# Kernel optimization log

Hardware: AMD Instinct MI355X
Metric: run time of the kernel (lower is better)

Reference implementation:

```python
import jax, jax.numpy as jnp
from jax import lax
import numpy as np

D_MODEL = 1024
BATCH = 4
SEQ = 4096
DEPTH = 4

N_MIXERS = 3
N_LAYERS_A = (DEPTH + 2) // 3
N_LAYERS_B = (DEPTH + 1) // 3
N_LAYERS_C = DEPTH // 3

EPS = 1e-6
NEG = -1e30
FORCE = 1e30
D_FF = 2816
FFN_RESID = 0.5
MOBA_HEADS = 16
MOBA_HEAD_DIM = D_MODEL // MOBA_HEADS
MOBA_BLOCK = 256
MOBA_TOPK = 3
MOBA_Q_CHUNK = 32
LRU_WIDTH = D_MODEL
LRU_BLOCKS = 4
LRU_BLOCK_W = LRU_WIDTH // LRU_BLOCKS
CONV_WIDTH = 4
LRU_C = 8.0
NSA_HEADS = 16
NSA_KV_GROUPS = 4
NSA_HEAD_DIM = 64
NSA_HPG = NSA_HEADS // NSA_KV_GROUPS
NSA_CMP_BLOCK = 32
NSA_CMP_STRIDE = 16
NSA_SEL_BLOCK = 64
NSA_TOPN = 16
NSA_LOCAL_BLOCKS = 2
NSA_WINDOW = 512
NSA_CMP_HIDDEN = 256
NSA_Q_CHUNK = 64
NSA_N_BRANCH = 3
NSA_KV_W = NSA_KV_GROUPS * NSA_HEAD_DIM
NSA_IN_WIDTH = NSA_HEADS * NSA_HEAD_DIM + 6 * NSA_KV_W + NSA_N_BRANCH * NSA_HEADS


F32 = jnp.float32


def rms_norm(x, g):
    xf = x.astype(F32)
    y = xf * lax.rsqrt(jnp.mean(xf * xf, axis=-1, keepdims=True) + EPS)
    return (y * g.astype(F32)).astype(x.dtype)


def swiglu_ffn(x, w_in, w_out):
    gate, up = jnp.split(x @ w_in, 2, axis=-1)
    return (jax.nn.silu(gate) * up) @ w_out


def moba_mixer(x, w_in, q_gain, k_gain, w_out):
    B, S, _ = x.shape
    H, hd, BS, Qc = MOBA_HEADS, MOBA_HEAD_DIM, MOBA_BLOCK, MOBA_Q_CHUNK
    nb = -(-S // BS)
    s_pad = nb * BS
    n_sel = min(MOBA_TOPK, nb)
    scale = hd ** -0.5
    q, k, v = jnp.split(x @ w_in, 3, axis=-1)
    q = rms_norm(q.reshape(B, S, H, hd), q_gain)
    k = rms_norm(k.reshape(B, S, H, hd), k_gain)
    v = v.reshape(B, S, H, hd)
    pad = ((0, 0), (0, s_pad - S), (0, 0), (0, 0))
    k_blk = jnp.pad(k, pad).reshape(B, nb, BS, H, hd).transpose(0, 3, 1, 2, 4)
    v_blk = jnp.pad(v, pad).reshape(B, nb, BS, H, hd).transpose(0, 3, 1, 2, 4)
    k_mean = jnp.mean(k_blk.astype(F32), axis=3).astype(k.dtype)
    n_chunks = S // Qc
    q_chunks = q.reshape(B, n_chunks, Qc, H, hd).transpose(1, 0, 3, 2, 4)
    b_ix = jnp.arange(B)[:, None, None, None]
    h_ix = jnp.arange(H)[None, :, None, None]
    blk_ids = jnp.arange(nb)

    def attend_chunk(args):
        ci, qc = args
        t0 = ci * Qc
        own = t0 // BS
        pos = t0 + jnp.arange(Qc)
        gate = jnp.einsum('bhqd,bhnd->bhqn', qc, k_mean, preferred_element_type=F32)
        gate = jnp.where(blk_ids < own, gate, NEG)
        _, sel = lax.top_k(gate, n_sel)
        sel_ok = sel < own
        k_sel = k_blk[b_ix, h_ix, sel]
        v_sel = v_blk[b_ix, h_ix, sel]
        k_own = lax.dynamic_index_in_dim(k_blk, own, axis=2, keepdims=False)
        v_own = lax.dynamic_index_in_dim(v_blk, own, axis=2, keepdims=False)
        s_own = jnp.einsum('bhqd,bhkd->bhqk', qc, k_own, preferred_element_type=F32) * scale
        own_mask = (own * BS + jnp.arange(BS))[None, :] <= pos[:, None]
        s_own = jnp.where(own_mask, s_own, NEG)
        s_sel = jnp.einsum('bhqd,bhqnkd->bhqnk', qc, k_sel, preferred_element_type=F32) * scale
        s_sel = jnp.where(sel_ok[..., None], s_sel, NEG).reshape(B, H, Qc, n_sel * BS)
        p = jax.nn.softmax(jnp.concatenate([s_own, s_sel], axis=-1), axis=-1).astype(v_blk.dtype)
        p_own = p[..., :BS]
        p_sel = p[..., BS:].reshape(B, H, Qc, n_sel, BS)
        return (jnp.einsum('bhqk,bhkd->bhqd', p_own, v_own)
                + jnp.einsum('bhqnk,bhqnkd->bhqd', p_sel, v_sel))

    o = lax.map(attend_chunk, (jnp.arange(n_chunks), q_chunks))
    o = o.transpose(1, 0, 3, 2, 4).reshape(B, S, H * hd)
    return o @ w_out


def _linear_recurrence(c1, c2):
    a1, b1 = c1
    a2, b2 = c2
    return a1 * a2, a2 * b1 + b2


def rglru_mixer(x, w_in, conv_w, conv_b, wa, ba, wx, bx, lam, w_out):
    B, S, _ = x.shape
    xb, yb = jnp.split(x @ w_in, 2, axis=-1)
    y = jax.nn.gelu(yb)
    xc = lax.conv_general_dilated(xb, conv_w, window_strides=(1,), padding=[(CONV_WIDTH - 1, 0)],
                                  dimension_numbers=('NWC', 'WIO', 'NWC'),
                                  feature_group_count=LRU_WIDTH) + conv_b
    xblk = xc.reshape(B, S, LRU_BLOCKS, LRU_BLOCK_W)
    r = jax.nn.sigmoid(jnp.einsum('bsnc,ncd->bsnd', xblk, wa).reshape(B, S, LRU_WIDTH) + ba).astype(F32)
    i = jax.nn.sigmoid(jnp.einsum('bsnc,ncd->bsnd', xblk, wx).reshape(B, S, LRU_WIDTH) + bx).astype(F32)
    log_a = -LRU_C * r * jax.nn.softplus(-lam.astype(F32))
    a = jnp.exp(log_a)
    mult = jnp.sqrt(-jnp.expm1(2.0 * log_a))
    mult = jnp.where((jnp.arange(S) == 0)[None, :, None], 1.0, mult)
    b = mult * i * xc.astype(F32)
    _, h = lax.associative_scan(_linear_recurrence, (a, b), axis=1)
    return (h.astype(x.dtype) * y) @ w_out


def nsa_mixer(x, w_in, gate_b, q_gain, kc_gain, ks_gain, kw_gain, pos_k, pos_v,
              ck_w1, ck_w2, cv_w1, cv_w2, w_out):
    B, S, _ = x.shape
    H, G, hpg, hd = NSA_HEADS, NSA_KV_GROUPS, NSA_HPG, NSA_HEAD_DIM
    l, d, ls, W, Qc = NSA_CMP_BLOCK, NSA_CMP_STRIDE, NSA_SEL_BLOCK, NSA_WINDOW, NSA_Q_CHUNK
    scale = hd ** -0.5
    n_cmp = (S - l) // d + 1
    n_slc = S // ls
    n_top = min(NSA_TOPN, n_slc)
    splits = [int(v) for v in np.cumsum([H * hd] + [NSA_KV_W] * 6)]
    q, kc, vc, ks, vs, kw, vw, g = jnp.split(x @ w_in, splits, axis=-1)
    q = rms_norm(q.reshape(B, S, G, hpg, hd), q_gain)
    gates = jax.nn.sigmoid(g + gate_b).reshape(B, S, G, hpg, NSA_N_BRANCH)
    cmp_idx = (jnp.arange(n_cmp) * d)[:, None] + jnp.arange(l)[None, :]

    def compress(t, pos_emb, w1, w2):
        blk = t.reshape(B, S, G, hd)[:, cmp_idx] + pos_emb[None, None, :, None, :]
        blk = blk.transpose(0, 1, 3, 2, 4).reshape(B, n_cmp, G, l * hd)
        return jax.nn.gelu(blk @ w1) @ w2

    k_cmp = rms_norm(compress(kc, pos_k, ck_w1, ck_w2), kc_gain)
    v_cmp = compress(vc, pos_v, cv_w1, cv_w2)
    cmp_end = jnp.arange(n_cmp) * d + l - 1
    c_start = jnp.arange(n_cmp) * d
    s_start = jnp.arange(n_slc) * ls
    overlap = ((c_start[:, None] < s_start[None, :] + ls)
               & (c_start[:, None] + l > s_start[None, :])).astype(F32)
    ks_blk = rms_norm(ks.reshape(B, S, G, hd), ks_gain).reshape(B, n_slc, ls, G, hd).transpose(0, 3, 1, 2, 4)
    vs_blk = vs.reshape(B, n_slc, ls, G, hd).transpose(0, 3, 1, 2, 4)
    wpad = ((0, 0), (W, 0), (0, 0), (0, 0))
    kw_pad = jnp.pad(rms_norm(kw.reshape(B, S, G, hd), kw_gain), wpad)
    vw_pad = jnp.pad(vw.reshape(B, S, G, hd), wpad)
    n_chunks = S // Qc
    q_chunks = q.reshape(B, n_chunks, Qc, G, hpg, hd).transpose(1, 0, 2, 3, 4, 5)
    g_chunks = gates.reshape(B, n_chunks, Qc, G, hpg, NSA_N_BRANCH).transpose(1, 0, 2, 3, 4, 5)
    b_ix = jnp.arange(B)[:, None, None, None]
    g_ix = jnp.arange(G)[None, :, None, None]
    blk_j = jnp.arange(n_slc)

    def attend_chunk(args):
        ci, qc, gc = args
        t0 = ci * Qc
        pos = t0 + jnp.arange(Qc)
        s_c = jnp.einsum('bqghd,bngd->bghqn', qc, k_cmp, preferred_element_type=F32) * scale
        m_c = cmp_end[None, :] <= pos[:, None]
        p_c = jnp.where(m_c, jax.nn.softmax(jnp.where(m_c, s_c, NEG), axis=-1), 0.0)
        o_c = jnp.einsum('bghqn,bngd->bqghd', p_c.astype(v_cmp.dtype), v_cmp)
        imp = jnp.einsum('bghqn,nj->bgqj', p_c, overlap)
        cur = (pos // ls)[:, None]
        forced = (blk_j[None, :] == 0) | ((cur - blk_j[None, :] >= 0) & (cur - blk_j[None, :] < NSA_LOCAL_BLOCKS))
        valid = (blk_j * ls)[None, :] <= pos[:, None]
        imp = jnp.where(valid, jnp.where(forced, FORCE, imp), NEG)
        _, sel = lax.top_k(imp, n_top)
        k_sel = ks_blk[b_ix, g_ix, sel]
        v_sel = vs_blk[b_ix, g_ix, sel]
        kpos = sel[..., None] * ls + jnp.arange(ls)
        m_s = (kpos <= pos[None, None, :, None, None])[:, :, None]
        s_s = jnp.einsum('bqghd,bgqnkd->bghqnk', qc, k_sel, preferred_element_type=F32) * scale
        s_s = jnp.where(m_s, s_s, NEG).reshape(B, G, hpg, Qc, n_top * ls)
        p_s = jax.nn.softmax(s_s, axis=-1).reshape(B, G, hpg, Qc, n_top, ls).astype(v_sel.dtype)
        o_s = jnp.einsum('bghqnk,bgqnkd->bqghd', p_s, v_sel)
        k_w = lax.dynamic_slice_in_dim(kw_pad, t0, W + Qc, axis=1)
        v_w = lax.dynamic_slice_in_dim(vw_pad, t0, W + Qc, axis=1)
        wpos = t0 - W + jnp.arange(W + Qc)
        m_w = ((wpos[None, :] <= pos[:, None]) & (wpos[None, :] > pos[:, None] - W) & (wpos[None, :] >= 0))
        s_w = jnp.einsum('bqghd,bkgd->bghqk', qc, k_w, preferred_element_type=F32) * scale
        p_w = jax.nn.softmax(jnp.where(m_w, s_w, NEG), axis=-1).astype(v_w.dtype)
        o_w = jnp.einsum('bghqk,bkgd->bqghd', p_w, v_w)
        return gc[..., 0:1] * o_c + gc[..., 1:2] * o_s + gc[..., 2:3] * o_w

    o = lax.map(attend_chunk, (jnp.arange(n_chunks), q_chunks, g_chunks))
    o = o.transpose(1, 0, 2, 3, 4, 5).reshape(B, S, H * hd)
    return o @ w_out


def _normal(k, shape, scale):
    return jax.random.normal(k, shape, F32) * scale


def setup_inputs(seed: int = 0) -> dict:
    key = jax.random.key(seed)
    ks = iter(jax.random.split(key, 40))
    D, F = D_MODEL, D_FF
    nA, nB, nC = N_LAYERS_A, N_LAYERS_B, N_LAYERS_C
    Wd, hdA, hdC = LRU_WIDTH, MOBA_HEAD_DIM, NSA_HEAD_DIM
    a0 = jax.random.uniform(next(ks), (nB, Wd), F32, minval=0.9, maxval=0.999)
    s = a0 ** (1.0 / LRU_C)
    return {
        "x": _normal(next(ks), (BATCH, SEQ, D), 1.0),
# ... rest of the reference not shown
```

## Files before the change

### kernel.hip

```cpp
#include <hip/hip_runtime.h>
#include <hip/hip_cooperative_groups.h>
#include <stdint.h>
#include <cstdio>
namespace cg = cooperative_groups;

typedef unsigned short u16;
typedef short bf16x8 __attribute__((ext_vector_type(8)));
typedef short s16x4 __attribute__((ext_vector_type(4)));
typedef float f32x4 __attribute__((ext_vector_type(4)));
typedef float f32x16 __attribute__((ext_vector_type(16)));
#define DI __device__ __forceinline__

constexpr int T_ = 16384, S_ = 4096, D_ = 1024, F_ = 2816;
constexpr float EPS_ = 1e-6f;
constexpr float LOG2E = 1.4426950408889634f;

#ifndef PROBE_DUP
#define PROBE_DUP 0
#endif
#ifndef MEGA
#define MEGA 1
#endif

constexpr size_t MB = 1024 * 1024;
// ... 85 lines not shown
    conv_job(p.in[18], nullptr, 1024, 1024, 1024, 1024, 0, nullptr, WT + W_MOUT, shm, vbid, vnb);
    conv_job(p.in[13], p.in[15], 256, 256, 2048, 2048, 2, nullptr, WT + W_EXT, shm, vbid, vnb);
  } else {
    conv_job(p.in[19], nullptr, 2608, 1024, 2816, 2608, 0, ng + 1024, WT + W_MIN, shm, vbid, vnb);
    conv_job(p.in[31], nullptr, 1024, 1024, 1024, 1024, 0, nullptr, WT + W_MOUT, shm, vbid, vnb);
    conv_job(p.in[27], nullptr, 256, 2048, 256, 256, 0, nullptr, WT + W_EXT, shm, vbid, vnb);
    conv_job(p.in[29], nullptr, 256, 2048, 256, 256, 0, nullptr, WT + W_EXT + 256 * 2048, shm, vbid, vnb);
  }
}
DI void convert_on_idle(const Params& p, int L, char* shm, int ntiles, int mask) {
  const int nb = (int)gridDim.x, bid = (int)blockIdx.x;
  const int rem = __builtin_amdgcn_readfirstlane(ntiles % nb);
  if (rem == 0) convert_layer(p, L, shm, bid, nb, mask);
  else if (bid >= rem) convert_layer(p, L, shm, bid - rem, nb - rem, mask);
}

constexpr int STG_LD = 260;
constexpr int BM = 256, BK = 64, HALF = 128, NXCD = 8, WGM = 8, HT = HALF * BK, SHM_B = 8 * HT * 2;

DI int lds_byte(int r, int c) {
  int st = (r >> 4) * 2 + (c >> 5), rr = r & 15, cc = c & 31, ob = rr * 64 + cc * 2;
  return st * 1024 + (ob ^ (((ob >> 9) & 1) << 5));
}
DI void stage_rc(int b, int& R, int& C) {
  int st = b / 1024, sb = b % 1024, swz = sb ^ (((sb >> 9) & 1) << 5);
  R = (st >> 1) * 16 + swz / 64; C = (st & 1) * 32 + (swz % 64) / 2;
}

DI void glds16(const void* sbase, unsigned voff, unsigned lds_addr) {
  unsigned keep;
  asm volatile("s_mov_b32 %0, m0\n\ts_mov_b32 m0, %3\n\ts_nop 0\n\tglobal_load_lds_dwordx4 %1, %2\n\ts_mov_b32 m0, %0"
               : "=&s"(keep) : "v"(voff), "s"(sbase), "s"(lds_addr) : "memory");
}
struct GemmArgs { const u16* A; int lda; const u16* Bt; int ldb; int M, N, K; int a_pn_shift; int b_pm_shift; int splitk; };

template <class Epi>
DI void gemm_phase(const GemmArgs& g, const Epi& epi, char* shmc) {
  u16* shm = (u16*)shmc;
  const int tid_ = tidx();
  const int lda = g.lda, ldb = g.ldb, K = g.K;
#define SA(b, h) (shm + ((b)*4 + (h)) * HT)
#define SB(b, h) (shm + ((b)*4 + 2 + (h)) * HT)
#define STAGE(P, BASE, LD, br, kt)                                                                                  \
  do {                                                                                                              \
    const u16* _ub = (BASE) + ((long)(br) * (LD) + (long)(kt)*BK);                                                  \
    const unsigned _la = lds0 + (unsigned)((char*)(P) - shmc);     \
    glds16(_ub, so_##LD[0], _la);                                                                                   \
    glds16(_ub, so_##LD[1], _la + 8192u);                                                                           \
  } while (0)
#define LDA(dst, b, h)                                                                                              \
  for (int m = 0; m < 4; ++m) for (int k = 0; k < 2; ++k)                                                           \
    dst[m][k] = *reinterpret_cast<const bf16x8*>((char*)SA(b, h) + lds_byte(wr * 64 + m * 16 + fr, k * 32 + fq * 8))
#define LDB(dst, b, h)                                                                                              \
  for (int n = 0; n < 2; ++n) for (int k = 0; k < 2; ++k)                                                           \
    dst[n][k] = *reinterpret_cast<const bf16x8*>((char*)SB(b, h) + lds_byte(wc * 32 + n * 16 + fr, k * 32 + fq * 8))
#define MMA(ai, bj, At_, Bt_)                                                                                       \
  do {                                                                                                              \
    __builtin_amdgcn_s_setprio(1);                                                                                  \
    for (int m = 0; m < 4; ++m) for (int n = 0; n < 2; ++n) for (int k = 0; k < 2; ++k)                             \
      acc[ai][bj][m][n] = __builtin_amdgcn_mfma_f32_16x16x32_bf16(Bt_[n][k], At_[m][k], acc[ai][bj][m][n], 0, 0, 0); \
    __builtin_amdgcn_s_setprio(0);                                                                                  \
  } while (0)
#define WAIT_V(n) asm volatile("s_waitcnt vmcnt(" #n ")" ::: "memory")
#define WAIT_L(n) asm volatile("s_waitcnt lgkmcnt(" #n ")" ::: "memory")
#define BAR __builtin_amdgcn_s_barrier()
#define SCHED __builtin_amdgcn_sched_barrier(0)

  const int nM = g.M / BM, nN = g.N / BM, nwg = nM * nN;
  const int wid = tid_ >> 6, lane = tid_ & 63, wr = wid >> 2, wc = wid & 3, fr = lane & 15, fq = lane >> 4;
  int nt = K / BK;
  asm volatile("" : "+s"(nt));
  const unsigned lds0 = (unsigned)__builtin_amdgcn_readfirstlane((int)((unsigned)(size_t)(__attribute__((address_space(3))) char*)shmc + (unsigned)(tid_ & ~63) * 16u));
  unsigned so_lda[2], so_ldb[2];
  for (int _i = 0; _i < 2; ++_i) { int _r, _c; stage_rc(tid_ * 16 + _i * 8192, _r, _c); so_lda[_i] = (unsigned)(_r * lda + _c) * 2u; so_ldb[_i] = (unsigned)(_r * ldb + _c) * 2u; }
#define TILE_COORDS(tile_, pm_, pn_)                                                                               \
  do {                                                                                                              \
    int wgid = (tile_);                                                                                             \
    { int q = nwg / NXCD, r = nwg % NXCD, xcd = wgid % NXCD, off = wgid / NXCD; wgid = (xcd < r ? xcd * (q + 1) : r * (q + 1) + (xcd - r) * q) + off; } \
    int nig = WGM * nN, gid = wgid / nig, fm = gid * WGM, gsz = min(nM - fm, WGM);                                  \
    pm_ = fm + ((wgid % nig) % gsz); pn_ = (wgid % nig) / gsz;                                                      \
  } while (0)
#define FIRST_STAGES(pm_, pn_)                                                                                      \
  do {                                                                                                              \
    const u16* A_ = g.A + (g.a_pn_shift >= 0 ? (size_t)((pn_) >> g.a_pn_shift) * K : 0);                            \
    const u16* Bt_ = g.Bt + (g.b_pm_shift >= 0 ? (size_t)((pm_) >> g.b_pm_shift) * ((size_t)g.N * K) : 0) + (g.splitk ? (size_t)(pn_) * K : 0); \
    const int bcB_ = g.splitk ? 0 : (pn_)*BM;                                                                        \
    STAGE(SB(0, 0), Bt_, ldb, bcB_, 0); STAGE(SA(0, 0), A_, lda, (pm_)*BM, 0);                                      \
    STAGE(SB(0, 1), Bt_, ldb, bcB_ + HALF, 0); STAGE(SA(0, 1), A_, lda, (pm_)*BM + HALF, 0);                        \
  } while (0)
  const int gstep = gdim();
  int tile = bidx(), pm = 0, pn = 0;
  if (tile < nwg) { TILE_COORDS(tile, pm, pn); FIRST_STAGES(pm, pn); }
  while (tile < nwg) {
    const int brow = pm * BM, bcol = pn * BM;
    const u16* __restrict__ A = g.A + (g.a_pn_shift >= 0 ? (size_t)(pn >> g.a_pn_shift) * K : 0);
    const u16* __restrict__ Bt = g.Bt + (g.b_pm_shift >= 0 ? (size_t)(pm >> g.b_pm_shift) * ((size_t)g.N * K) : 0) + (g.splitk ? (size_t)pn * K : 0);
    const int bcolB = g.splitk ? 0 : bcol;
    f32x4 acc[2][2][4][2] = {};
    bf16x8 At[4][2], B0[2][2], B1[2][2];
    if (wr == 1) BAR;
    WAIT_V(4); BAR;
    STAGE(SB(1, 0), Bt, ldb, bcolB, 1); STAGE(SA(1, 0), A, lda, brow, 1); STAGE(SB(1, 1), Bt, ldb, bcolB + HALF, 1);
    WAIT_V(6); BAR;
    for (int t = 0; t < nt - 2; t += 2) {
      LDB(B0, 0, 0); SCHED; LDA(At, 0, 0); STAGE(SA(1, 1), A, lda, brow + HALF, t + 1);
      WAIT_L(8); BAR; WAIT_L(0); MMA(0, 0, At, B0); BAR; SCHED;
      LDB(B1, 0, 1); STAGE(SB(0, 0), Bt, ldb, bcolB, t + 2);
      BAR; WAIT_L(0); MMA(0, 1, At, B1); BAR;
      LDA(At, 0, 1); STAGE(SA(0, 0), A, lda, brow, t + 2);
      BAR; WAIT_L(0); MMA(1, 0, At, B0); BAR; SCHED;
      STAGE(SB(0, 1), Bt, ldb, bcolB + HALF, t + 2);
      WAIT_V(6); BAR; MMA(1, 1, At, B1); BAR;
      LDB(B0, 1, 0); SCHED; LDA(At, 1, 0); STAGE(SA(0, 1), A, lda, brow + HALF, t + 2);
      WAIT_L(8); BAR; WAIT_L(0); MMA(0, 0, At, B0); BAR; SCHED;
      LDB(B1, 1, 1); STAGE(SB(1, 0), Bt, ldb, bcolB, t + 3);
      BAR; WAIT_L(0); MMA(0, 1, At, B1); BAR;
      LDA(At, 1, 1); STAGE(SA(1, 0), A, lda, brow, t + 3);
      BAR; WAIT_L(0); MMA(1, 0, At, B0); BAR; SCHED;
      STAGE(SB(1, 1), Bt, ldb, bcolB + HALF, t + 3);
      WAIT_V(6); BAR; MMA(1, 1, At, B1); BAR;
    }
    { LDB(B0, 0, 0); LDA(At, 0, 0); STAGE(SA(1, 1), A, lda, brow + HALF, nt - 1);
      BAR; WAIT_L(0); MMA(0, 0, At, B0); BAR;
      LDB(B1, 0, 1); BAR; WAIT_L(0); MMA(0, 1, At, B1); BAR;
      LDA(At, 0, 1); WAIT_V(4); BAR; WAIT_L(0); MMA(1, 0, At, B0); MMA(1, 1, At, B1); BAR; }
    { LDB(B0, 1, 0); LDA(At, 1, 0); WAIT_V(2); BAR; WAIT_L(0); MMA(0, 0, At, B0); BAR;
      LDB(B1, 1, 1); WAIT_V(0); BAR; WAIT_L(0); MMA(0, 1, At, B1); BAR;
      LDA(At, 1, 1); BAR; WAIT_L(0); MMA(1, 0, At, B0); MMA(1, 1, At, B1); BAR; }
    if (wr == 0) BAR;
    const int ntile = tile + gstep; int npm = 0, npn = 0;
    if (ntile < nwg) { TILE_COORDS(ntile, npm, npn); FIRST_STAGES(npm, npn); }
    {
      int t2 = threadIdx.x;
      asm volatile("" : "+v"(t2));
      const int wid2 = t2 >> 6, lane2 = t2 & 63, wr2 = wid2 >> 2, wc2 = wid2 & 3, fr2 = lane2 & 15, fq2 = lane2 >> 4;
      if constexpr (Epi::REGMODE) {
        epi.reg(acc, shmc + 65536, brow, pn, t2);
      } else {
      float* stg = (float*)(shmc + 65536);
      typename Epi::Pre pre[2];
      epi.pre(pre[0], brow, pn, wid2, lane2);
#pragma unroll
      for (int q = 0; q < 4; ++q) {
        if (q > 0) __syncthreads();
        if (wr2 == (q & 1)) {
#pragma unroll
          for (int m = 0; m < 4; ++m)
#pragma unroll
            for (int bj = 0; bj < 2; ++bj)
#pragma unroll
              for (int n = 0; n < 2; ++n)
                *(f32x4*)(stg + (m * 16 + fr2) * STG_LD + bj * 128 + wc2 * 32 + n * 16 + fq2 * 4) = acc[q >> 1][bj][m][n];
// ... 134 lines not shown
          const float r2 = rsqrtf(ss * (1.f / 64.f) + EPS_);
#pragma unroll
          for (int j = 0; j < 8; ++j) { v[j] = v[j] * r2 * gn[j]; cs[j] += v[j]; }
          uint4 o4; o4.x = pack2(v[0], v[1]); o4.y = pack2(v[2], v[3]); o4.z = pack2(v[4], v[5]); o4.w = pack2(v[6], v[7]);
          *(uint4*)(KN + (size_t)(brow + ai * 128 + row) * 1024 + (pn - 4) * 256 + seg * 8) = o4;
        }
#pragma unroll
        for (int j = 0; j < 8; ++j) cs[j] += __shfl_xor(cs[j], 32);
        if (lane < 32) {
#pragma unroll
          for (int j = 0; j < 8; ++j) red[wid * 256 + seg * 8 + j] = cs[j];
        }
        __syncthreads();
        if (t2 < 256) { float sm = 0.f;
#pragma unroll
          for (int w8 = 0; w8 < 8; ++w8) sm += red[w8 * 256 + t2];
          ksum += sm; }
      } else {
#pragma unroll
        for (int i = 0; i < 8; ++i) {
          const int item = t2 + 512 * i, rg = item & 15, col = item >> 4;
          unsigned uu[4];
#pragma unroll
          for (int q = 0; q < 4; ++q) uu[q] = (unsigned)st[(rg * 8 + 2 * q) * 264 + col] | ((unsigned)st[(rg * 8 + 2 * q + 1) * 264 + col] << 16);
          uint4 o4; o4.x = uu[0]; o4.y = uu[1]; o4.z = uu[2]; o4.w = uu[3];
          *(uint4*)(VT + (size_t)(b * 1024 + (pn - 8) * 256 + col) * S_ + tloc + ai * 128 + rg * 8) = o4;
        }
      }
    }
    if (pn >= 4 && pn < 8 && t2 < 256) KMEAN[((size_t)(b * 16 + (pn - 4) * 4 + (t2 >> 6)) * 16 + nblk) * 64 + (t2 & 63)] = ksum * (1.f / 256.f);
  }
};

struct EpiPartial {
  float* P; int M;
  static constexpr bool REGMODE = true;
  struct Pre {};
  DI void pre(Pre&, int, int, int, int) const {}
  DI void operator()(const Pre&, const float*, int, int, int, int) const {}
  DI void reg(const AccT& acc, char* lds, int brow, int pn, int t2) const {
    const int wid = t2 >> 6, lane = t2 & 63, wr = wid >> 2, wc = wid & 3, fr = lane & 15, fq = lane >> 4;
#pragma unroll
    for (int ai = 0; ai < 2; ++ai)
#pragma unroll
      for (int m = 0; m < 4; ++m) {
        float* rowp = P + ((size_t)pn * M + brow + ai * 128 + wr * 64 + m * 16 + fr) * 256;
#pragma unroll
        for (int bj = 0; bj < 2; ++bj)
#pragma unroll
          for (int n = 0; n < 2; ++n) *(f32x4*)(rowp + bj * 128 + wc * 32 + n * 16 + fq * 4) = acc[ai][bj][m][n];
      }
  }
};

struct EpiSwiglu {
  u16* O; const float* ssq;
  static constexpr bool REGMODE = true;
  DI void reg(const AccT& acc, char* lds, int brow, int pn, int t2) const {
    const int wid = t2 >> 6, lane = t2 & 63, wr = wid >> 2, wc = wid & 3, fr = lane & 15, fq = lane >> 4;
    u16* st = (u16*)lds;
    f32x4 pq[8];
#pragma unroll
    for (int q = 0; q < 8; ++q) pq[q] = *(const f32x4*)(ssq + (size_t)(brow + (q >> 2) * 128 + wr * 64 + (q & 3) * 16 + fr) * 4);
#pragma unroll
    for (int ai = 0; ai < 2; ++ai)
#pragma unroll
      for (int m = 0; m < 4; ++m) {
        const int rl = ai * 128 + wr * 64 + m * 16 + fr;
        const f32x4 q4 = pq[ai * 4 + m];
        const float rs = rsqrtf(((q4[0] + q4[1]) + (q4[2] + q4[3])) * (1.f / 1024.f) + EPS_);
#pragma unroll
        for (int n = 0; n < 2; ++n) {
          const f32x4 gt = acc[ai][0][m][n] * rs, up = acc[ai][1][m][n] * rs;
          f32x4 v;
#pragma unroll
          for (int j = 0; j < 4; ++j) v[j] = gt[j] * sigmoidf(gt[j]) * up[j];
          uint2 w; w.x = pack2(v[0], v[1]); w.y = pack2(v[2], v[3]);
          *(uint2*)(st + rl * 136 + wc * 32 + n * 16 + fq * 4) = w;
        }
      }
    __syncthreads();
#pragma unroll
    for (int i = 0; i < 8; ++i) {
      const int c = t2 + 512 * i, row = c >> 4, seg = c & 15;
      const uint4 w = *(const uint4*)(st + row * 136 + seg * 8);
      *(uint4*)(O + (size_t)(brow + row) * F_ + pn * 128 + seg * 8) = w;
    }
  }
  struct Pre {};
  DI void pre(Pre&, int, int, int, int) const {}
  DI void operator()(const Pre&, const float* stg, int brow, int pn, int wv, int lane) const {
    const int l32 = lane & 31;
#pragma unroll 4
    for (int rp = wv; rp < 32; rp += 8) {
      const int rr = rp * 2 + (lane >> 5), row = brow + rr;
      const float rs = row_rstd(ssq, row);
      const f32x4 gt = *(const f32x4*)(stg + rr * STG_LD + l32 * 4) * rs, up = *(const f32x4*)(stg + rr * STG_LD + 128 + l32 * 4) * rs;
      f32x4 v;
#pragma unroll
      for (int j = 0; j < 4; ++j) v[j] = gt[j] * sigmoidf(gt[j]) * up[j];
      uint2 w; w.x = pack2(v[0], v[1]); w.y = pack2(v[2], v[3]);
      *(uint2*)(O + (size_t)row * F_ + pn * 128 + l32 * 4) = w;
    }
  }
};

struct EpiResid {
  static constexpr bool REGMODE = false;
  DI void reg(const AccT&, char*, int, int, int) const {}
  float* fout; u16* hb; float* ssq_next; float scale;
  struct Pre { uint2 h[8]; };
  DI void pre(Pre& p, int brow, int pn, int wv, int lane) const {
#pragma unroll
    for (int q = 0; q < 8; ++q) p.h[q] = *(const uint2*)(hb + (size_t)(brow + wv + q * 8) * D_ + pn * 256 + lane * 4);
  }
  DI void operator()(const Pre& p, const float* stg, int brow, int pn, int wv, int lane) const {
#pragma unroll
    for (int q = 0; q < 8; ++q) {
      const int rr = wv + q * 8, row = brow + rr;
      const size_t idx = (size_t)row * D_ + pn * 256 + lane * 4;
      const uint2 xw = p.h[q];
      f32x4 hv = {bf2f((u16)(xw.x & 0xffff)), bf2f((u16)(xw.x >> 16)), bf2f((u16)(xw.y & 0xffff)), bf2f((u16)(xw.y >> 16))};
      hv = hv + *(const f32x4*)(stg + rr * STG_LD + lane * 4) * scale;
      if (fout) *(f32x4*)(fout + idx) = hv;
      uint2 w; w.x = pack2(hv[0], hv[1]); w.y = pack2(hv[2], hv[3]);
      *(uint2*)(hb + idx) = w;
      if (ssq_next) {
        float sq = hv[0] * hv[0] + hv[1] * hv[1] + hv[2] * hv[2] + hv[3] * hv[3];
#pragma unroll
        for (int o = 1; o < 64; o <<= 1) sq += __shfl_xor(sq, o);
        if (lane == 0) ssq_next[(size_t)row * 4 + pn] = sq;
      }
    }
  }
};

struct EpiLruGate {
  static constexpr bool REGMODE = false;
  DI void reg(const AccT&, char*, int, int, int) const {}
  const float* ba; const float* bx; const float* lam; const u16* xc; float* a; float* b;
  struct Pre {};
  DI void pre(Pre&, int, int, int, int) const {}
  DI void operator()(const Pre&, const float* stg, int brow, int pn, int wv, int lane) const {
    const int l32 = lane & 31;
    const int ch = (pn >> 1) * 256 + (pn & 1) * 128 + l32 * 4;
    const f32x4 vba = *(const f32x4*)(ba + ch), vbx = *(const f32x4*)(bx + ch), vl = *(const f32x4*)(lam + ch);
    f32x4 sp;
#pragma unroll
    for (int j = 0; j < 4; ++j) sp[j] = __logf(1.f + __expf(-vl[j]));
#pragma unroll 2
    for (int rp = wv; rp < 32; rp += 8) {
      const int rr = rp * 2 + (lane >> 5), row = brow + rr;
      const size_t idx = (size_t)row * D_ + ch;
      const uint2 xw = *(const uint2*)(xc + idx);
      const float xv[4] = {bf2f((u16)(xw.x & 0xffff)), bf2f((u16)(xw.x >> 16)), bf2f((u16)(xw.y & 0xffff)), bf2f((u16)(xw.y >> 16))};
      const f32x4 ra = *(const f32x4*)(stg + rr * STG_LD + l32 * 4), ia = *(const f32x4*)(stg + rr * STG_LD + 128 + l32 * 4);
      f32x4 av, bv;
#pragma unroll
      for (int j = 0; j < 4; ++j) {
        const float r = sigmoidf(ra[j] + vba[j]), ig = sigmoidf(ia[j] + vbx[j]);
        const float la = -8.f * r * sp[j];
        const float x2 = 2.f * la;
        float mult = sqrtf((x2 > -0.05f) ? -x2 * (1.f + x2 * (0.5f + x2 * (0.16666667f + x2 * 0.041666667f))) : 1.f - __expf(x2));
        if ((row & (S_ - 1)) == 0) mult = 1.f;
// ... 449 lines not shown
      __syncthreads();
    }
  }
  const int nth = vnb * 512, gt = vbid * 512 + tid;
  if (mode == 2)
  for (int i = gt; i < T_ * 48; i += nth) {
    const int t = i / 48, c = i - t * 48;
    GATES[i] = sigmoidf(bf2f(RAW[(size_t)t * 2816 + 2560 + c]) + gate_b[c]);
  }
  if (mode == 1)
  for (int i = gt; i < 4096 * 256; i += nth) {
    const int row = i >> 8, c8 = (i & 255) * 8, ii = c8 >> 6, d = c8 & 63;
    const int n = row & 255, g = (row >> 8) & 3, b = row >> 10;
    uint4 wk = make_uint4(0, 0, 0, 0), wv = wk;
    if (n < 255) {
      const size_t t = (size_t)b * S_ + n * 16 + ii;
      const uint4 rk = *(const uint4*)(RAW + t * 2816 + 1024 + g * 64 + d);
      const uint4 rv = *(const uint4*)(RAW + t * 2816 + 1280 + g * 64 + d);
      const unsigned ku[4] = {rk.x, rk.y, rk.z, rk.w}, vu[4] = {rv.x, rv.y, rv.z, rv.w};
      unsigned ko[4], vo[4];
#pragma unroll
      for (int q = 0; q < 4; ++q) {
        const int e = ii * 64 + d + 2 * q;
        ko[q] = pack2(bf2f((u16)(ku[q] & 0xffff)) + pos_k[e], bf2f((u16)(ku[q] >> 16)) + pos_k[e + 1]);
        vo[q] = pack2(bf2f((u16)(vu[q] & 0xffff)) + pos_v[e], bf2f((u16)(vu[q] >> 16)) + pos_v[e + 1]);
      }
      wk = make_uint4(ko[0], ko[1], ko[2], ko[3]); wv = make_uint4(vo[0], vo[1], vo[2], vo[3]);
    }
    *(uint4*)(AK + (size_t)row * 2048 + c8) = wk;
    *(uint4*)(AV + (size_t)row * 2048 + c8) = wv;
  }
}

DI void nsa_cmp2(const float* PART, const float* w2k, const float* w2v, const float* kcg, u16* KCMP, u16* VCMPT, char* shm) {
  const int tid = tidx(); const int wv = tid >> 6, lane = tid & 63;
  float* hbuf = (float*)shm + wv * 256;
  for (int rw = bidx() * 8 + wv; rw < 8192; rw += gdim() * 8) {
    const int which = rw >> 12, row = rw & 4095;
    const float* w2 = which ? w2v : w2k;
    {
      const float* pp = PART + (size_t)rw * 256 + lane * 4;
      f32x4 hsum = *(const f32x4*)(pp) + *(const f32x4*)(pp + (size_t)8192 * 256) + *(const f32x4*)(pp + (size_t)2 * 8192 * 256) + *(const f32x4*)(pp + (size_t)3 * 8192 * 256);
      f32x4 hg; hg[0] = bf2f(f2bf(gelu_t(hsum[0]))); hg[1] = bf2f(f2bf(gelu_t(hsum[1]))); hg[2] = bf2f(f2bf(gelu_t(hsum[2]))); hg[3] = bf2f(f2bf(gelu_t(hsum[3])));
      *(f32x4*)(hbuf + lane * 4) = hg;
    }
    float acc = 0.f;
#pragma unroll 8
    for (int k0 = 0; k0 < 256; k0 += 4) {
      const f32x4 hv = *(const f32x4*)(hbuf + k0);
      acc += hv[0] * w2[(k0 + 0) * 64 + lane];
      acc += hv[1] * w2[(k0 + 1) * 64 + lane];
      acc += hv[2] * w2[(k0 + 2) * 64 + lane];
      acc += hv[3] * w2[(k0 + 3) * 64 + lane];
    }
    if (which == 0) {
      float ss = acc * acc;
#pragma unroll
      for (int o = 1; o < 64; o <<= 1) ss += __shfl_xor(ss, o);
      const float rs = rsqrtf(ss * (1.f / 64.f) + EPS_);
      KCMP[(size_t)row * 64 + lane] = f2bf(acc * rs * kcg[lane]);
    } else {
      const int bg = row >> 8, n = row & 255;
      VCMPT[((size_t)bg * 64 + lane) * 256 + n] = f2bf(acc);
    }
  }
}

DI void nsa_attn(const u16* RAW, const Params& p, char* scr, char* shm) {
  const u16* KSN = (const u16*)(scr + N_KSN); const u16* KWN = (const u16*)(scr + N_KWN);
  const u16* VST = (const u16*)(scr + N_VST); const u16* VWT = (const u16*)(scr + N_VWT);
  const u16* KCMP = (const u16*)(scr + N_KCMP); const u16* VCMPT = (const u16*)(scr + N_VCMPT);
  const float* GATES = (const float*)(scr + N_GATES); u16* O = (u16*)(scr + N_O);
  const float* qgain = p.in[21];
  u16* Ks = (u16*)shm; u16* Vs = Ks + 64 * KLD;
  int* list = (int*)(Ks + 4 * 64 * KLD);
  unsigned* selm = (unsigned*)(list + 64);
  unsigned* misc = selm + 128;
  float* invs = (float*)(misc + 4);
  float* totl = invs + 256;
  float* impH = totl;
  const int tid = tidx(), wv = tid >> 6, lane = tid & 63, r = lane & 31, hf = lane >> 5;
  const int hh = wv & 3, qh = wv >> 2;
  for (int it0 = bidx(); it0 < 1024; it0 += gdim()) {
    const int rnd = it0 >> 8, idx = it0 & 255, sub = idx & 15, ci = idx >> 4;
    const int c = (rnd == 0) ? 63 - ci : (rnd == 1) ? 32 + ci : (rnd == 2) ? 31 - ci : ci;
    const int b = sub >> 2, g = sub & 3, h = g * 4 + hh;
// ... 172 lines not shown
      if (op == OP_UP1) { if (L == 0) convert_on_idle(p, 0, shm, (T_ / 256) * (2 * F_ / 256), 2); }
      else convert_on_idle(p, L + 1, shm, (T_ / 256) * (2 * F_ / 256), 3);
    } break;
    case OP_DN1: case OP_DN2: {
      const bool first = (op == OP_DN1);
      GemmArgs g{HID, F_, WT + (first ? W_DN1 : W_DN2), F_, T_, D_, F_, -1, -1};
      float* nx = first ? SSQ + SSQ_STRIDE : (L < 3 ? SSQ : nullptr);
      if (PROBE_DUP & 64) { gemm_phase(g, EpiStore{(u16*)(scr + 100 * MB), D_, nullptr, 1 << 30}, shm); __syncthreads(); }
      gemm_phase(g, EpiResid{(!first && L == 3) ? p.out : nullptr, HB, nx, 0.5f}, shm);
    } break;
    case OP_IN: {
      const int N = (kind == 0) ? 3072 : (kind == 1) ? 2048 : 2816;
      GemmArgs g{HB, D_, WT + W_MIN, D_, T_, N, D_, -1, -1};
      if (kind == 0) gemm_phase(g, EpiMobaIn{(u16*)scr, SSQ + SSQ_STRIDE, p.in[8] + j * 64, (u16*)(scr + A_KN), (u16*)(scr + A_VT), (float*)(scr + A_KMEAN)}, shm);
      else gemm_phase(g, EpiStore{(u16*)scr, N, SSQ + SSQ_STRIDE, (kind == 1) ? 1024 : (1 << 30)}, shm);
    } break;
    case OP_OUT: {
      const u16* Oa = (const u16*)(scr + L_HY);
      GemmArgs g{Oa, D_, WT + W_MOUT, D_, T_, D_, D_, -1, -1};
      if (PROBE_DUP & 64) { gemm_phase(g, EpiStore{(u16*)(scr + 100 * MB), D_, nullptr, 1 << 30}, shm); __syncthreads(); }
      gemm_phase(g, EpiResid{nullptr, HB, SSQ + 2 * SSQ_STRIDE, 1.0f}, shm);
    } break;
    case OP_M1:
      if (kind == 0) moba_prep((const u16*)scr, p.in[8] + j * 64, (u16*)(scr + A_KN), (u16*)(scr + A_VT), (float*)(scr + A_KMEAN), shm);
      else if (kind == 1) lru_conv((const u16*)scr, p.in[11], p.in[12], (u16*)(scr + L_XC));
      else nsa_prep((const u16*)scr, p, scr, shm, 1, (int)blockIdx.x, (int)gridDim.x);
      break;
    case OP_M2:
      if (kind == 0) moba_attn((const u16*)scr, p.in[7] + j * 64, (const u16*)(scr + A_KN), (const u16*)(scr + A_VT), (const float*)(scr + A_KMEAN), (u16*)(scr + A_O), shm);
      else if (kind == 1) {
        GemmArgs g{(const u16*)(scr + L_XC), D_, WT + W_EXT, 256, T_, 2048, 256, 1, -1};
        gemm_phase(g, EpiLruGate{p.in[14], p.in[16], p.in[17], (const u16*)(scr + L_XC), (float*)(scr + L_A), (float*)(scr + L_B)}, shm);
      } else {
        GemmArgs g1{(const u16*)(scr + N_AK), 2048, WT + W_EXT, 2048, 8192, 1024, 512, 0, 4, 1};
        gemm_phase(g1, EpiPartial{(float*)(scr + 176 * MB), 8192}, shm);
        { const int nb = (int)gridDim.x, bid = (int)blockIdx.x;
          if (nb > 128) { if (bid >= 128) nsa_prep((const u16*)scr, p, scr, shm, 2, bid - 128, nb - 128); }
          else nsa_prep((const u16*)scr, p, scr, shm, 2, bid, nb); }
      }
      break;
    case OP_M3:
      if (kind == 1) lru_scan1((const float*)(scr + L_A), (const float*)(scr + L_B), (float*)(ws + OFF_PC), (float*)(ws + OFF_HC));
      else if (kind == 2) nsa_cmp2((const float*)(scr + 176 * MB), p.in[28], p.in[30], p.in[22], (u16*)(scr + N_KCMP), (u16*)(scr + N_VCMPT), shm);
      break;
    case OP_M4:
      if (kind == 1) lru_scan2((const float*)(scr + L_A), (const float*)(scr + L_B), (const float*)(ws + OFF_PC), (const float*)(ws + OFF_HC), (const u16*)scr, (u16*)(scr + L_HY));
      else if (kind == 2) nsa_attn((const u16*)scr, p, scr, shm);
      break;
  }
}

#if MEGA
constexpr size_t OFF_BAR = 133 * MB;
constexpr int LDS_ST = 143360 - 32;
DI unsigned ld_agent(const unsigned* p) { return __hip_atomic_load(p, __ATOMIC_RELAXED, __HIP_MEMORY_SCOPE_AGENT); }
DI unsigned add_agent(unsigned* p) { return __hip_atomic_fetch_add(p, 1u, __ATOMIC_RELAXED, __HIP_MEMORY_SCOPE_AGENT); }
DI unsigned xcc_id() { return (unsigned)__builtin_amdgcn_s_getreg((3 << 11) | 20) & 0xFu; }
DI void bar_post(unsigned* bar) { if (tidx() == 0) (void)add_agent(&bar[1024 + 32 * xcc_id()]); }
DI void bar_setup(unsigned* bar, char* shm) {
  if (tidx() == 0) {
    const unsigned x = xcc_id(); unsigned nloc = 1, nx = 0;
    for (unsigned j = 0; j < 16; ++j) { const unsigned c = ld_agent(&bar[1024 + 32 * j]); nx += (c > 0u) ? 1u : 0u; if (j == x) nloc = c; }
    volatile unsigned* st = (volatile unsigned*)(shm + LDS_ST);
    st[0] = nloc; st[1] = nx; st[2] = x;
  }
  __syncthreads();
}
DI void grid_bar(unsigned* bar, char* shm) {
  asm volatile("s_waitcnt vmcnt(0)" ::: "memory");
  __syncthreads();
  if (tidx() == 0) {
    volatile unsigned* st = (volatile unsigned*)(shm + LDS_ST);
    const unsigned nloc = st[0], nx = st[1], x = st[2];
    const unsigned old = add_agent(&bar[32 * x]);
    const unsigned gen = old / nloc;
    if (old + 1u == (gen + 1u) * nloc) {
// ... 145 lines not shown
```

Baseline: 4.217 ms.

## Drop split-K partials for NSA compression GEMM and rewrite residual epilogue

The NSA compression MLP first-layer GEMM no longer uses split-K with fp32 partial buffers reduced in nsa_cmp2. It now runs as a full-K GEMM that stores bf16 hidden activations directly, and nsa_cmp2 reads those bf16 rows. This removes large fp32 partial writes and reads but leaves fewer tiles (only 32 workgroups busy on the GEMM while the rest run nsa_prep). The residual epilogue also changes to register mode: the scaled accumulator is staged as bf16 through LDS and then added to the residual with wide 16-byte vector loads and stores. This rounds the GEMM output to bf16 before the residual add, a small precision change.

```diff
diff --git a/kernel.hip b/kernel.hip
--- a/kernel.hip
+++ b/kernel.hip
@@ -141,7 +141,7 @@
   asm volatile("s_mov_b32 %0, m0\n\ts_mov_b32 m0, %3\n\ts_nop 0\n\tglobal_load_lds_dwordx4 %1, %2\n\ts_mov_b32 m0, %0"
                : "=&s"(keep) : "v"(voff), "s"(sbase), "s"(lds_addr) : "memory");
 }
-struct GemmArgs { const u16* A; int lda; const u16* Bt; int ldb; int M, N, K; int a_pn_shift; int b_pm_shift; int splitk; };
+struct GemmArgs { const u16* A; int lda; const u16* Bt; int ldb; int M, N, K; int a_pn_shift; int b_pm_shift; };
 
 template <class Epi>
 DI void gemm_phase(const GemmArgs& g, const Epi& epi, char* shmc) {
@@ -192,10 +192,9 @@
 #define FIRST_STAGES(pm_, pn_)                                                                                      \
   do {                                                                                                              \
     const u16* A_ = g.A + (g.a_pn_shift >= 0 ? (size_t)((pn_) >> g.a_pn_shift) * K : 0);                            \
-    const u16* Bt_ = g.Bt + (g.b_pm_shift >= 0 ? (size_t)((pm_) >> g.b_pm_shift) * ((size_t)g.N * K) : 0) + (g.splitk ? (size_t)(pn_) * K : 0); \
-    const int bcB_ = g.splitk ? 0 : (pn_)*BM;                                                                        \
-    STAGE(SB(0, 0), Bt_, ldb, bcB_, 0); STAGE(SA(0, 0), A_, lda, (pm_)*BM, 0);                                      \
-    STAGE(SB(0, 1), Bt_, ldb, bcB_ + HALF, 0); STAGE(SA(0, 1), A_, lda, (pm_)*BM + HALF, 0);                        \
+    const u16* Bt_ = g.Bt + (g.b_pm_shift >= 0 ? (size_t)((pm_) >> g.b_pm_shift) * ((size_t)g.N * K) : 0);          \
+    STAGE(SB(0, 0), Bt_, ldb, (pn_)*BM, 0); STAGE(SA(0, 0), A_, lda, (pm_)*BM, 0);                                  \
+    STAGE(SB(0, 1), Bt_, ldb, (pn_)*BM + HALF, 0); STAGE(SA(0, 1), A_, lda, (pm_)*BM + HALF, 0);                    \
   } while (0)
   const int gstep = gdim();
   int tile = bidx(), pm = 0, pn = 0;
@@ -203,30 +202,29 @@
   while (tile < nwg) {
     const int brow = pm * BM, bcol = pn * BM;
     const u16* __restrict__ A = g.A + (g.a_pn_shift >= 0 ? (size_t)(pn >> g.a_pn_shift) * K : 0);
-    const u16* __restrict__ Bt = g.Bt + (g.b_pm_shift >= 0 ? (size_t)(pm >> g.b_pm_shift) * ((size_t)g.N * K) : 0) + (g.splitk ? (size_t)pn * K : 0);
-    const int bcolB = g.splitk ? 0 : bcol;
+    const u16* __restrict__ Bt = g.Bt + (g.b_pm_shift >= 0 ? (size_t)(pm >> g.b_pm_shift) * ((size_t)g.N * K) : 0);
     f32x4 acc[2][2][4][2] = {};
     bf16x8 At[4][2], B0[2][2], B1[2][2];
     if (wr == 1) BAR;
     WAIT_V(4); BAR;
-    STAGE(SB(1, 0), Bt, ldb, bcolB, 1); STAGE(SA(1, 0), A, lda, brow, 1); STAGE(SB(1, 1), Bt, ldb, bcolB + HALF, 1);
+    STAGE(SB(1, 0), Bt, ldb, bcol, 1); STAGE(SA(1, 0), A, lda, brow, 1); STAGE(SB(1, 1), Bt, ldb, bcol + HALF, 1);
     WAIT_V(6); BAR;
     for (int t = 0; t < nt - 2; t += 2) {
       LDB(B0, 0, 0); SCHED; LDA(At, 0, 0); STAGE(SA(1, 1), A, lda, brow + HALF, t + 1);
       WAIT_L(8); BAR; WAIT_L(0); MMA(0, 0, At, B0); BAR; SCHED;
-      LDB(B1, 0, 1); STAGE(SB(0, 0), Bt, ldb, bcolB, t + 2);
+      LDB(B1, 0, 1); STAGE(SB(0, 0), Bt, ldb, bcol, t + 2);
       BAR; WAIT_L(0); MMA(0, 1, At, B1); BAR;
       LDA(At, 0, 1); STAGE(SA(0, 0), A, lda, brow, t + 2);
       BAR; WAIT_L(0); MMA(1, 0, At, B0); BAR; SCHED;
-      STAGE(SB(0, 1), Bt, ldb, bcolB + HALF, t + 2);
+      STAGE(SB(0, 1), Bt, ldb, bcol + HALF, t + 2);
       WAIT_V(6); BAR; MMA(1, 1, At, B1); BAR;
       LDB(B0, 1, 0); SCHED; LDA(At, 1, 0); STAGE(SA(0, 1), A, lda, brow + HALF, t + 2);
       WAIT_L(8); BAR; WAIT_L(0); MMA(0, 0, At, B0); BAR; SCHED;
-      LDB(B1, 1, 1); STAGE(SB(1, 0), Bt, ldb, bcolB, t + 3);
+      LDB(B1, 1, 1); STAGE(SB(1, 0), Bt, ldb, bcol, t + 3);
       BAR; WAIT_L(0); MMA(0, 1, At, B1); BAR;
       LDA(At, 1, 1); STAGE(SA(1, 0), A, lda, brow, t + 3);
       BAR; WAIT_L(0); MMA(1, 0, At, B0); BAR; SCHED;
-      STAGE(SB(1, 1), Bt, ldb, bcolB + HALF, t + 3);
+      STAGE(SB(1, 1), Bt, ldb, bcol + HALF, t + 3);
       WAIT_V(6); BAR; MMA(1, 1, At, B1); BAR;
     }
     { LDB(B0, 0, 0); LDA(At, 0, 0); STAGE(SA(1, 1), A, lda, brow + HALF, nt - 1);
@@ -427,27 +425,6 @@
   }
 };
 
-struct EpiPartial {
-  float* P; int M;
-  static constexpr bool REGMODE = true;
-  struct Pre {};
-  DI void pre(Pre&, int, int, int, int) const {}
-  DI void operator()(const Pre&, const float*, int, int, int, int) const {}
-  DI void reg(const AccT& acc, char* lds, int brow, int pn, int t2) const {
-    const int wid = t2 >> 6, lane = t2 & 63, wr = wid >> 2, wc = wid & 3, fr = lane & 15, fq = lane >> 4;
-#pragma unroll
-    for (int ai = 0; ai < 2; ++ai)
-#pragma unroll
-      for (int m = 0; m < 4; ++m) {
-        float* rowp = P + ((size_t)pn * M + brow + ai * 128 + wr * 64 + m * 16 + fr) * 256;
-#pragma unroll
-        for (int bj = 0; bj < 2; ++bj)
-#pragma unroll
-          for (int n = 0; n < 2; ++n) *(f32x4*)(rowp + bj * 128 + wc * 32 + n * 16 + fq * 4) = acc[ai][bj][m][n];
-      }
-  }
-};
-
 struct EpiSwiglu {
   u16* O; const float* ssq;
   static constexpr bool REGMODE = true;
@@ -501,30 +478,53 @@
 };
 
 struct EpiResid {
-  static constexpr bool REGMODE = false;
-  DI void reg(const AccT&, char*, int, int, int) const {}
   float* fout; u16* hb; float* ssq_next; float scale;
-  struct Pre { uint2 h[8]; };
-  DI void pre(Pre& p, int brow, int pn, int wv, int lane) const {
-#pragma unroll
-    for (int q = 0; q < 8; ++q) p.h[q] = *(const uint2*)(hb + (size_t)(brow + wv + q * 8) * D_ + pn * 256 + lane * 4);
-  }
-  DI void operator()(const Pre& p, const float* stg, int brow, int pn, int wv, int lane) const {
-#pragma unroll
-    for (int q = 0; q < 8; ++q) {
-      const int rr = wv + q * 8, row = brow + rr;
-      const size_t idx = (size_t)row * D_ + pn * 256 + lane * 4;
-      const uint2 xw = p.h[q];
-      f32x4 hv = {bf2f((u16)(xw.x & 0xffff)), bf2f((u16)(xw.x >> 16)), bf2f((u16)(xw.y & 0xffff)), bf2f((u16)(xw.y >> 16))};
-      hv = hv + *(const f32x4*)(stg + rr * STG_LD + lane * 4) * scale;
-      if (fout) *(f32x4*)(fout + idx) = hv;
-      uint2 w; w.x = pack2(hv[0], hv[1]); w.y = pack2(hv[2], hv[3]);
-      *(uint2*)(hb + idx) = w;
-      if (ssq_next) {
-        float sq = hv[0] * hv[0] + hv[1] * hv[1] + hv[2] * hv[2] + hv[3] * hv[3];
-#pragma unroll
-        for (int o = 1; o < 64; o <<= 1) sq += __shfl_xor(sq, o);
-        if (lane == 0) ssq_next[(size_t)row * 4 + pn] = sq;
+  static constexpr bool REGMODE = true;
+  struct Pre {};
+  DI void pre(Pre&, int, int, int, int) const {}
+  DI void operator()(const Pre&, const float*, int, int, int, int) const {}
+  DI void reg(const AccT& acc, char* lds, int brow, int pn, int t2) const {
+    const int wid = t2 >> 6, lane = t2 & 63, wr = wid >> 2, wc = wid & 3, fr = lane & 15, fq = lane >> 4;
+    u16* st = (u16*)lds;
+#pragma unroll
+    for (int ai = 0; ai < 2; ++ai) {
+      if (ai == 1) __syncthreads();
+      uint4 hq[8];
+#pragma unroll
+      for (int i = 0; i < 8; ++i) { const int c = t2 + 512 * i; hq[i] = *(const uint4*)(hb + (size_t)(brow + ai * 128 + (c >> 5)) * D_ + pn * 256 + (c & 31) * 8); }
+#pragma unroll
+      for (int m = 0; m < 4; ++m) {
+        const int rl = wr * 64 + m * 16 + fr;
+#pragma unroll
+        for (int bj = 0; bj < 2; ++bj)
+#pragma unroll
+          for (int n = 0; n < 2; ++n) {
+            const f32x4 v = acc[ai][bj][m][n] * scale;
+            uint2 w; w.x = pack2(v[0], v[1]); w.y = pack2(v[2], v[3]);
+            *(uint2*)(st + rl * 264 + bj * 128 + wc * 32 + n * 16 + fq * 4) = w;
+          }
+      }
+      __syncthreads();
+#pragma unroll
+      for (int i = 0; i < 8; ++i) {
+        const int c = t2 + 512 * i, row = c >> 5, seg = c & 31;
+        const uint4 dw = *(const uint4*)(st + row * 264 + seg * 8);
+        const unsigned du[4] = {dw.x, dw.y, dw.z, dw.w}, hu[4] = {hq[i].x, hq[i].y, hq[i].z, hq[i].w};
+        float hv[8]; float sq = 0.f;
+#pragma unroll
+        for (int q = 0; q < 4; ++q) {
+          hv[2 * q] = bf2f((u16)(hu[q] & 0xffff)) + bf2f((u16)(du[q] & 0xffff));
+          hv[2 * q + 1] = bf2f((u16)(hu[q] >> 16)) + bf2f((u16)(du[q] >> 16));
+          sq += hv[2 * q] * hv[2 * q] + hv[2 * q + 1] * hv[2 * q + 1];
+        }
+        const size_t idx = (size_t)(brow + ai * 128 + row) * D_ + pn * 256 + seg * 8;
+        if (fout) { *(f32x4*)(fout + idx) = (f32x4){hv[0], hv[1], hv[2], hv[3]}; *(f32x4*)(fout + idx + 4) = (f32x4){hv[4], hv[5], hv[6], hv[7]}; }
+        uint4 o4; o4.x = pack2(hv[0], hv[1]); o4.y = pack2(hv[2], hv[3]); o4.z = pack2(hv[4], hv[5]); o4.w = pack2(hv[6], hv[7]);
+        *(uint4*)(hb + idx) = o4;
+        if (ssq_next) {
+          sq += __shfl_xor(sq, 1); sq += __shfl_xor(sq, 2); sq += __shfl_xor(sq, 4); sq += __shfl_xor(sq, 8); sq += __shfl_xor(sq, 16);
+          if (seg == 0) ssq_next[(size_t)(brow + ai * 128 + row) * 4 + pn] = sq;
+        }
       }
     }
   }
@@ -1040,26 +1040,22 @@
   }
 }
 
-DI void nsa_cmp2(const float* PART, const float* w2k, const float* w2v, const float* kcg, u16* KCMP, u16* VCMPT, char* shm) {
+DI void nsa_cmp2(const u16* HK, const u16* HV, const float* w2k, const float* w2v, const float* kcg, u16* KCMP, u16* VCMPT) {
   const int tid = tidx(); const int wv = tid >> 6, lane = tid & 63;
-  float* hbuf = (float*)shm + wv * 256;
   for (int rw = bidx() * 8 + wv; rw < 8192; rw += gdim() * 8) {
     const int which = rw >> 12, row = rw & 4095;
+    const u16* hrow = (which ? HV : HK) + (size_t)row * 256;
     const float* w2 = which ? w2v : w2k;
-    {
-      const float* pp = PART + (size_t)rw * 256 + lane * 4;
-      f32x4 hsum = *(const f32x4*)(pp) + *(const f32x4*)(pp + (size_t)8192 * 256) + *(const f32x4*)(pp + (size_t)2 * 8192 * 256) + *(const f32x4*)(pp + (size_t)3 * 8192 * 256);
-      f32x4 hg; hg[0] = bf2f(f2bf(gelu_t(hsum[0]))); hg[1] = bf2f(f2bf(gelu_t(hsum[1]))); hg[2] = bf2f(f2bf(gelu_t(hsum[2]))); hg[3] = bf2f(f2bf(gelu_t(hsum[3])));
-      *(f32x4*)(hbuf + lane * 4) = hg;
-    }
     float acc = 0.f;
-#pragma unroll 8
-    for (int k0 = 0; k0 < 256; k0 += 4) {
-      const f32x4 hv = *(const f32x4*)(hbuf + k0);
-      acc += hv[0] * w2[(k0 + 0) * 64 + lane];
-      acc += hv[1] * w2[(k0 + 1) * 64 + lane];
-      acc += hv[2] * w2[(k0 + 2) * 64 + lane];
-      acc += hv[3] * w2[(k0 + 3) * 64 + lane];
+#pragma unroll 4
+    for (int k0 = 0; k0 < 256; k0 += 8) {
+      const uint4 hw = *(const uint4*)(hrow + k0);
+      const unsigned uu[4] = {hw.x, hw.y, hw.z, hw.w};
+#pragma unroll
+      for (int u = 0; u < 4; ++u) {
+        acc += bf2f((u16)(uu[u] & 0xffff)) * w2[(k0 + 2 * u) * 64 + lane];
+        acc += bf2f((u16)(uu[u] >> 16)) * w2[(k0 + 2 * u + 1) * 64 + lane];
+      }
     }
     if (which == 0) {
       float ss = acc * acc;
@@ -1298,16 +1294,16 @@
         GemmArgs g{(const u16*)(scr + L_XC), D_, WT + W_EXT, 256, T_, 2048, 256, 1, -1};
         gemm_phase(g, EpiLruGate{p.in[14], p.in[16], p.in[17], (const u16*)(scr + L_XC), (float*)(scr + L_A), (float*)(scr + L_B)}, shm);
       } else {
-        GemmArgs g1{(const u16*)(scr + N_AK), 2048, WT + W_EXT, 2048, 8192, 1024, 512, 0, 4, 1};
-        gemm_phase(g1, EpiPartial{(float*)(scr + 176 * MB), 8192}, shm);
+        GemmArgs g1{(const u16*)(scr + N_AK), 2048, WT + W_EXT, 2048, 8192, 256, 2048, -1, 4};
+        gemm_phase(g1, EpiStore{(u16*)(scr + N_HK), 256, nullptr, 0}, shm);
         { const int nb = (int)gridDim.x, bid = (int)blockIdx.x;
-          if (nb > 128) { if (bid >= 128) nsa_prep((const u16*)scr, p, scr, shm, 2, bid - 128, nb - 128); }
+          if (nb > 32) { if (bid >= 32) nsa_prep((const u16*)scr, p, scr, shm, 2, bid - 32, nb - 32); }
           else nsa_prep((const u16*)scr, p, scr, shm, 2, bid, nb); }
       }
       break;
     case OP_M3:
       if (kind == 1) lru_scan1((const float*)(scr + L_A), (const float*)(scr + L_B), (float*)(ws + OFF_PC), (float*)(ws + OFF_HC));
-      else if (kind == 2) nsa_cmp2((const float*)(scr + 176 * MB), p.in[28], p.in[30], p.in[22], (u16*)(scr + N_KCMP), (u16*)(scr + N_VCMPT), shm);
+      else if (kind == 2) nsa_cmp2((const u16*)(scr + N_HK), (const u16*)(scr + N_HV), p.in[28], p.in[30], p.in[22], (u16*)(scr + N_KCMP), (u16*)(scr + N_VCMPT));
       break;
     case OP_M4:
       if (kind == 1) lru_scan2((const float*)(scr + L_A), (const float*)(scr + L_B), (const float*)(ws + OFF_PC), (const float*)(ws + OFF_HC), (const u16*)scr, (u16*)(scr + L_HY));
```

Result: no change. 4.150 ms (-1.6%).
